# Performance work log

Measured on AMD Instinct MI355X. Metric: run time of the kernel, lower is better.

## Reference

```python
"""Hybrid YOCO-style decoder trunk: differential-attention layers, then dilated sliding-window layers that all read one shared K/V.

Inputs:  x (BATCH, SEQ, D_MODEL) float32 plus per-layer parameters (see setup_inputs).
Output:  (BATCH, SEQ, D_MODEL) residual stream after DEPTH layers.

Layers 0..N_A-1 : pre-RMSNorm -> causal differential attention (QK-norm, rotary) -> residual;
                  pre-RMSNorm -> squared-ReLU MLP -> residual.
After layer N_A-1 (including its MLP) one K/V set for all three dilation groups is projected
from the residual stream (RMSNorm, k-norm, rotary on k) and reused by every later layer.
Layers N_A..DEPTH-1 : pre-RMSNorm -> own query projection -> three head groups of causal dilated
                  sliding-window attention, (window, dilation) = (128,1), (512,4), (2048,16),
                  keys gathered by stride; the per-head outputs of the groups are mixed with weights
                  proportional to their softmax denominators -> output projection -> residual;
                  pre-RMSNorm -> squared-ReLU MLP -> residual.
"""
import math
import jax, jax.numpy as jnp
from jax import lax

D_MODEL = 1024
BATCH = 8
SEQ = 2048
DEPTH = 4

HEAD_DIM = 64
N_A_LAYERS = DEPTH // 2
N_B_LAYERS = DEPTH - N_A_LAYERS
DIFF_HEADS = D_MODEL // (2 * HEAD_DIM)
DIL_GROUPS = ((128, 1), (512, 4), (2048, 16))
N_GROUPS = len(DIL_GROUPS)
DIL_HEADS = D_MODEL // HEAD_DIM
D_FF = 4 * D_MODEL
ROPE_THETA = 10000.0
BLOCK = 128
LAM_STD = 0.1
EPS = 1e-6


def rms_norm(x, gain):
    xf = x.astype(jnp.float32)
    y = xf * lax.rsqrt(jnp.mean(xf * xf, axis=-1, keepdims=True) + EPS)
    return (y * gain.astype(jnp.float32)).astype(x.dtype)


def rope_tables(seq, dim):
    inv = 1.0 / (ROPE_THETA ** (jnp.arange(0, dim, 2, dtype=jnp.float32) / dim))
    ang = jnp.arange(seq, dtype=jnp.float32)[:, None] * inv[None, :]
    return jnp.cos(ang), jnp.sin(ang)


def apply_rope(x, cos, sin):
    d2 = x.shape[-1] // 2
    x1, x2 = x[..., :d2], x[..., d2:]
    c = cos[None, :, None, :].astype(x.dtype)
    s = sin[None, :, None, :].astype(x.dtype)
    return jnp.concatenate([x1 * c - x2 * s, x2 * c + x1 * s], axis=-1)


def squared_relu_mlp(x, gain, w_up, w_down):
    h = rms_norm(x, gain)
    return jnp.square(jax.nn.relu(h @ w_up)) @ w_down


def diff_attention(h, w_qkv, q_gain, k_gain, lam_q1, lam_k1, lam_q2, lam_k2, sub_gain, lam_init, cos, sin):
    '''Causal differential attention. h: (B,S,D_MODEL) -> (B,S,D_MODEL) before output projection.'''
    B, S, _ = h.shape
    H, D = DIFF_HEADS, HEAD_DIM
    q, k, v = jnp.split(h @ w_qkv, 3, axis=-1)
    q = apply_rope(rms_norm(q.reshape(B, S, 2 * H, D), q_gain), cos, sin).reshape(B, S, H, 2, D)
    k = apply_rope(rms_norm(k.reshape(B, S, 2 * H, D), k_gain), cos, sin).reshape(B, S, H, 2, D)
    v = v.reshape(B, S, H, 2 * D)
    f32 = jnp.float32
    lam = (jnp.exp(jnp.sum(lam_q1.astype(f32) * lam_k1.astype(f32)))
           - jnp.exp(jnp.sum(lam_q2.astype(f32) * lam_k2.astype(f32))) + lam_init)
    scale = D ** -0.5
    outs = []
    for i in range(S // BLOCK):
        n_k = (i + 1) * BLOCK
        q_blk = q[:, i * BLOCK:n_k]
        s = jnp.einsum('bqhcd,bkhcd->bhcqk', q_blk, k[:, :n_k]).astype(f32) * scale
        qpos = i * BLOCK + jnp.arange(BLOCK)
        kpos = jnp.arange(n_k)
        s = jnp.where(kpos[None, :] <= qpos[:, None], s, -jnp.inf)
        p = jax.nn.softmax(s, axis=-1)
        a = p[:, :, 0] - lam * p[:, :, 1]
        outs.append(jnp.einsum('bhqk,bkhe->bqhe', a.astype(v.dtype), v[:, :n_k]))
    o = jnp.concatenate(outs, axis=1)
    o = rms_norm(o, sub_gain) * (1.0 - lam_init)
    return o.reshape(B, S, H * 2 * D)


def dilated_group_attention(q, k, v, window, dilation):
    '''Causal dilated sliding window: query t attends t - j*dilation, j = 0..window/dilation.
    q,k,v: (B,S,H,D). Returns output (B,S,H,D) float32 and log-denominator (B,S,H) float32.'''
    B, S, H, D = q.shape
    r = dilation
    L = S // r
    span = window // dilation
    nb = -(-L // BLOCK)
    Lp = nb * BLOCK
    Z = B * r

    def to_sub(a):
        a = a.reshape(B, L, r, H, D).transpose(0, 2, 1, 3, 4).reshape(Z, L, H, D)
        return jnp.pad(a, ((0, 0), (0, Lp - L), (0, 0), (0, 0)))

    def with_prev(a):
        a = jnp.pad(a, ((0, 0), (BLOCK, 0), (0, 0), (0, 0))).reshape(Z, nb + 1, BLOCK, H, D)
        return jnp.concatenate([a[:, :-1], a[:, 1:]], axis=2)

    qb = to_sub(q).reshape(Z, nb, BLOCK, H, D)
    kb = with_prev(to_sub(k))
    vb = with_prev(to_sub(v))
    s = jnp.einsum('znqhd,znkhd->znhqk', qb, kb).astype(jnp.float32) * (D ** -0.5)
    blk = jnp.arange(nb)[:, None, None] * BLOCK
    qi = blk + jnp.arange(BLOCK)[None, :, None]
    kj = blk - BLOCK + jnp.arange(2 * BLOCK)[None, None, :]
    dist = qi - kj
    valid = (dist >= 0) & (dist <= span) & (kj >= 0)
    s = jnp.where(valid[None, :, None], s, -jnp.inf)
    m = jnp.max(s, axis=-1, keepdims=True)
    p = jnp.exp(s - m)
    den = jnp.sum(p, axis=-1)
    o = jnp.einsum('znhqk,znkhd->znqhd', p.astype(vb.dtype), vb).astype(jnp.float32)
    o = o / jnp.transpose(den, (0, 1, 3, 2))[..., None]
    lse = jnp.transpose(m[..., 0] + jnp.log(den), (0, 1, 3, 2))
    o = o.reshape(Z, Lp, H, D)[:, :L].reshape(B, r, L, H, D).transpose(0, 2, 1, 3, 4).reshape(B, S, H, D)
    lse = lse.reshape(Z, Lp, H)[:, :L].reshape(B, r, L, H).transpose(0, 2, 1, 3).reshape(B, S, H)
    return o, lse


def shared_kv(x, kv_norm, kv_w, kv_k_gain, cos, sin):
    '''One K/V for all dilation groups, computed once. Returns k, v: (B,S,G,H,D).'''
    B, S, _ = x.shape
    G, H, D = N_GROUPS, DIL_HEADS, HEAD_DIM
    k, v = jnp.split(rms_norm(x, kv_norm) @ kv_w, 2, axis=-1)
    k = rms_norm(k.reshape(B, S, G, H, D), kv_k_gain[:, None, :])
    k = apply_rope(k.reshape(B, S, G * H, D), cos, sin).reshape(B, S, G, H, D)
    return k, v.reshape(B, S, G, H, D)


def dilated_mixer(x, norm_gain, w_q, q_gain, w_o, k_sh, v_sh, cos, sin):
    B, S, _ = x.shape
    G, H, D = N_GROUPS, DIL_HEADS, HEAD_DIM
    q = rms_norm(rms_norm(x, norm_gain) @ w_q, jnp.ones((), x.dtype)).reshape(B, S, G, H, D) if False else (rms_norm(x, norm_gain) @ w_q).reshape(B, S, G, H, D)
    q = rms_norm(q, q_gain[:, None, :])
    q = apply_rope(q.reshape(B, S, G * H, D), cos, sin).reshape(B, S, G, H, D)
    outs, lses = [], []
    for g, (window, dilation) in enumerate(DIL_GROUPS):
        o_g, lse_g = dilated_group_attention(q[:, :, g], k_sh[:, :, g], v_sh[:, :, g], window, dilation)
        outs.append(o_g)
        lses.append(lse_g)
    wts = jax.nn.softmax(jnp.stack(lses, axis=0), axis=0)
    o = jnp.sum(wts[..., None] * jnp.stack(outs, axis=0), axis=0)
    return o.astype(x.dtype).reshape(B, S, H * D) @ w_o


def setup_inputs(seed: int = 0) -> dict:
    key = jax.random.key(seed)
    ks = jax.random.split(key, 21)
    f32 = jnp.float32
    nA, nB, G, D = N_A_LAYERS, N_B_LAYERS, N_GROUPS, HEAD_DIM

    def w(k, shape, fan_in):
        return jax.random.normal(k, shape, f32) * (fan_in ** -0.5)

    def gain(k, shape):
        return 1.0 + 0.02 * jax.random.normal(k, shape, f32)

    return {
        'x': jax.random.normal(ks[0], (BATCH, SEQ, D_MODEL), f32),
        'a_norm': gain(ks[1], (nA, D_MODEL)),
        'a_w_qkv': w(ks[2], (nA, D_MODEL, 3 * D_MODEL), D_MODEL),
        'a_q_gain': gain(ks[3], (nA, D)),
        'a_k_gain': gain(ks[4], (nA, D)),
        'a_lam_q1': LAM_STD * jax.random.normal(ks[5], (nA, D), f32),
        'a_lam_k1': LAM_STD * jax.random.normal(ks[6], (nA, D), f32),
        'a_lam_q2': LAM_STD * jax.random.normal(ks[7], (nA, D), f32),
        'a_lam_k2': LAM_STD * jax.random.normal(ks[8], (nA, D), f32),
        'a_sub_gain': gain(ks[9], (nA, 2 * D)),
        'a_w_o': w(ks[10], (nA, D_MODEL, D_MODEL), D_MODEL),
        'kv_norm': gain(ks[11], (D_MODEL,)),
        'kv_w': w(ks[12], (D_MODEL, 2 * G * DIL_HEADS * D), D_MODEL),
        'kv_k_gain': gain(ks[13], (G, D)),
        'b_norm': gain(ks[14], (nB, D_MODEL)),
        'b_w_q': w(ks[15], (nB, D_MODEL, G * DIL_HEADS * D), D_MODEL),
        'b_q_gain': gain(ks[16], (nB, G, D)),
        'b_w_o': w(ks[17], (nB, DIL_HEADS * D, D_MODEL), DIL_HEADS * D),
        'm_norm': gain(ks[18], (DEPTH, D_MODEL)),
        'm_w_up': w(ks[19], (DEPTH, D_MODEL, D_FF), D_MODEL),
        'm_w_down': w(ks[20], (DEPTH, D_FF, D_MODEL), D_FF),
    }


def reference(x, a_norm, a_w_qkv, a_q_gain, a_k_gain, a_lam_q1, a_lam_k1, a_lam_q2, a_lam_k2,
              a_sub_gain, a_w_o, kv_norm, kv_w, kv_k_gain, b_norm, b_w_q, b_q_gain, b_w_o,
              m_norm, m_w_up, m_w_down):
    S = x.shape[1]
    cos, sin = rope_tables(S, HEAD_DIM)
    k_sh, v_sh = None, None
    for layer in range(DEPTH):
        if layer < N_A_LAYERS:
            lam_init = 0.8 - 0.6 * math.exp(-0.3 * layer)
            h = rms_norm(x, a_norm[layer])
            att = diff_attention(h, a_w_qkv[layer], a_q_gain[layer], a_k_gain[layer],
                                 a_lam_q1[layer], a_lam_k1[layer], a_lam_q2[layer], a_lam_k2[layer],
                                 a_sub_gain[layer], lam_init, cos, sin)
            x = x + att @ a_w_o[layer]
        else:
            if layer == N_A_LAYERS:
                k_sh, v_sh = shared_kv(x, kv_norm, kv_w, kv_k_gain, cos, sin)
            bl = layer - N_A_LAYERS
            x = x + dilated_mixer(x, b_norm[bl], b_w_q[bl], b_q_gain[bl], b_w_o[bl], k_sh, v_sh, cos, sin)
        x = x + squared_relu_mlp(x, m_norm[layer], m_w_up[layer], m_w_down[layer])
    return x
```

## Files before the change

kernel.hip:

```cpp
#include <hip/hip_runtime.h>
#include <cstdio>
#include <cstdint>

namespace pg8 {
#define PG8_LAS __attribute__((address_space(3)))
typedef unsigned short bf16_t;
typedef short bf16x8 __attribute__((ext_vector_type(8)));
typedef float f32x4 __attribute__((ext_vector_type(4)));
typedef unsigned u32x4 __attribute__((ext_vector_type(4)));
constexpr int BM = 256, BK = 64, HALF = 128, HTB = HALF * BK * 2  , STAGE_BYTES = 8 * HTB, NXCD = 8, WGM = 8;

__host__ __device__ __forceinline__ int lds_byte(int r, int c) { const int st = (r >> 4) * 2 + (c >> 5), rr = r & 15, cc = c & 31, ob = rr * 64 + cc * 2; return st * 1024 + (ob ^ (((ob >> 9) & 1) << 5)); }
__host__ __device__ __forceinline__ void stage_rc(int b, int& R, int& C) { const int st = b / 1024, sb = b % 1024, swz = sb ^ (((sb >> 9) & 1) << 5); R = (st >> 1) * 16 + swz / 64; C = (st & 1) * 32 + (swz % 64) / 2; }
__host__ __device__ __forceinline__ int perm32(int rho) { const int n = rho >> 4, i = rho & 15; return 8 * (i >> 2) + 4 * n + (i & 3); }

struct Unit { int pm, pn; };
struct Gemm { const bf16_t* A; const bf16_t* Bt; int M, N, K; const bf16_t* A2; const bf16_t* Bt2; int pn_split; };

struct StaticOrder {
    int nM, nN, nwg, G, c;
    __host__ __device__ void init(int M, int N, int G_, int c_) { nM = M / BM; nN = N / BM; nwg = nM * nN; G = G_; c = c_; }
    __host__ __device__ bool next(int i, Unit& u) const {
        const long L = (long)i * G + c; if (L >= nwg) return false;
        int wgid = (int)L; { const int q = nwg / NXCD, r = nwg % NXCD, xcd = wgid % NXCD, off = wgid / NXCD; wgid = (xcd < r ? xcd * (q + 1) : r * (q + 1) + (xcd - r) * q) + off; }
        const int nig = WGM * nN, gid = wgid / nig, fm = gid * WGM, gsz = (nM - fm) < WGM ? (nM - fm) : WGM;
        u.pm = fm + ((wgid % nig) % gsz); u.pn = (wgid % nig) / gsz; return true;
    }
    __device__ __forceinline__ void a_ready(const Unit&) const {}
    __device__ __forceinline__ void done(const Unit&) const {}
};

struct GroupOrder {
    int nN, nwg, G, c;
    __host__ __device__ void init(int M, int N, int G_, int c_) { nN = N / BM; nwg = (M / BM) * nN; G = G_; c = c_; }
    __host__ __device__ bool next(int i, Unit& u) const {
        const long T = (long)i * G + c; if (T >= nwg) return false;
        const int t = (int)T, r = t & 31, x = (t >> 5) & 7, uu = r + 32 * (t >> 8);
        u.pm = 8 * x + (uu & 7); u.pn = uu >> 3; return true;
    }
    __device__ __forceinline__ void a_ready(const Unit&) const {}
    __device__ __forceinline__ void done(const Unit&) const {}
};


__device__ __forceinline__ unsigned cvt_pk_bf16(float lo, float hi) { unsigned r; asm volatile("v_cvt_pk_bf16_f32 %0, %1, %2" : "=v"(r) : "v"(lo), "v"(hi)); return r; }
constexpr int MROWS = 16384;
constexpr float RMS_EPS = 1e-6f;
#define EPI_G __attribute__((address_space(1)))
#define EPI_ROW(ai, m) (u.pm * BM + (ai) * HALF + wr * 64 + (m) * 16 + fr)
__device__ __forceinline__ float xsum_16_32(float s) {
    { auto r = __builtin_amdgcn_permlane16_swap(__float_as_uint(s), __float_as_uint(s), false, false); s = __uint_as_float(r[0]) + __uint_as_float(r[1]); }
    { auto r = __builtin_amdgcn_permlane32_swap(__float_as_uint(s), __float_as_uint(s), false, false); s = __uint_as_float(r[0]) + __uint_as_float(r[1]); }
    return s;
}
__device__ __forceinline__ void row_rs8(float (&rs)[8], const float* planes, int row0  , int fq) {
    f32x4 pr[8];
#pragma unroll
    for (int g = 0; g < 8; ++g) pr[g] = *(const EPI_G f32x4*)(planes + ((size_t)fq * MROWS + row0 + (g >> 2) * HALF + (g & 3) * 16) * 4);
#pragma unroll
    for (int g = 0; g < 8; ++g) { float s = (pr[g][0] + pr[g][1]) + (pr[g][2] + pr[g][3]); s = xsum_16_32(s); rs[g] = __builtin_amdgcn_rsqf(s * (1.0f / 1024.0f) + RMS_EPS); }
}
constexpr int RSC_OFF = 131072 + 4096, RSC_TAG = RSC_OFF + 1024;
__device__ __forceinline__ void rs_clear(PG8_LAS unsigned char* lds, int wr, int wc, int lane) { if (wc == 0 && lane == 0) *(PG8_LAS int*)(lds + RSC_TAG + wr * 4) = -1; }
__device__ __forceinline__ void rs_get(float (&rs)[8], PG8_LAS unsigned char* lds, const float* planes, int pm, int row0, int wr, int wc, int fr, int fq) {
    const int tag = __builtin_amdgcn_readfirstlane(*(const PG8_LAS int*)(lds + RSC_TAG + wr * 4));
    PG8_LAS f32x4* c = (PG8_LAS f32x4*)(lds + RSC_OFF + (wr * 16 + fr) * 32);
    if (tag == pm) { const f32x4 a = c[0], b = c[1]; rs[0] = a[0]; rs[1] = a[1]; rs[2] = a[2]; rs[3] = a[3]; rs[4] = b[0]; rs[5] = b[1]; rs[6] = b[2]; rs[7] = b[3]; }
    else { row_rs8(rs, planes, row0, fq);
        if (wc == 0) { if (fq == 0) { c[0] = (f32x4){rs[0], rs[1], rs[2], rs[3]}; c[1] = (f32x4){rs[4], rs[5], rs[6], rs[7]}; }
            asm volatile("s_waitcnt lgkmcnt(0)" ::: "memory");
            if (fr == 0 && fq == 0) *(PG8_LAS int*)(lds + RSC_TAG + wr * 4) = pm; } }
}
struct EpiHead {
    static constexpr bool PERM = true, AFTER_DRAIN = false;
    bf16_t* outkv; bf16_t* outq; size_t sec_stride; int nk, nv; const float* gaink; const float* gainq; int dil, qg0;
    const float* rsp; const float* cs;
    int bsl = 16;
    __device__ __forceinline__ void operator()(const f32x4 (&acc)[2][2][4][2], const Unit& u, int wr, int wc, int fr, int fq, PG8_LAS unsigned char* lds) const {
        const int sec = u.pn >> 2, tcol = (u.pn & 3) * 256 + wc * 64, sq = sec - nk - nv;
        const int mode = sec < nk ? 1 : (sq < 0 ? 0 : 2);
        bf16_t* O = sq < 0 ? outkv + (size_t)sec * sec_stride : outq + (size_t)sq * sec_stride;
        const float* gain = sq < 0 ? gaink + 64 * sec : gainq + 64 * sq;
        const int hd = (u.pn & 3) * 4 + wc; const int grp_ = dil ? (sec < nk ? sec : (sq < 0 ? sec - nk : qg0 + sq)) : 0; const int rsh_ = 2 * grp_, lsh_ = 11 - rsh_, cmask_ = (1 << rsh_) - 1;
#define EPI_HM(row_) (O + ((((size_t)((row_) >> 11) * bsl + hd) << 11) + ((((row_) & 2047) & cmask_) << lsh_) + (((row_) & 2047) >> rsh_)) * 64 + 8 * fq)
        const int row0 = EPI_ROW(0, 0);
        float rs[8]; rs_get(rs, lds, rsp, u.pm, row0, wr, wc, fr, fq);
        if (mode != 0) {
            const float qs = mode == 2 ? 0.125f * 1.4426950408889634f : 1.0f;
            f32x4 ccN[2], scN[2], g1[2], g2[2];
#pragma unroll
            for (int n = 0; n < 2; ++n) { const float* ct0 = cs + (size_t)(row0 & 2047) * 32 + 8 * fq; ccN[n] = *(const EPI_G f32x4*)(ct0 + 4 * n); scN[n] = *(const EPI_G f32x4*)(ct0 + 2048 * 32 + 4 * n);
// ... 198 lines not shown
        if (!has_next) break;
#pragma unroll
        for (int a = 0; a < 2; ++a)
#pragma unroll
            for (int b = 0; b < 2; ++b)
#pragma unroll
                for (int m = 0; m < 4; ++m)
#pragma unroll
                    for (int n = 0; n < 2; ++n) acc[a][b][m][n] = (f32x4){0.f, 0.f, 0.f, 0.f};
        cur = nxt; cA = nA; cB = nB; ++ui;
        if constexpr (ALIGN_EPI) { if (wr == 1) PG8_BAR; }
    }
    PG8_WAIT_V(0);
    if constexpr (!ALIGN_EPI) { if (wr == 0) PG8_BAR; }
    PG8_BAR;
    if constexpr (Epi::AFTER_DRAIN) { E.fused(acc, cur, wr, wc, fr, fq, lds, wid, lane); S.done(cur); }
#undef PG8_SA
#undef PG8_SB
#undef PG8_STAGE
#undef PG8_LDA
#undef PG8_LDB
#undef PG8_MMA
#undef PG8_WAIT_V
#undef PG8_WAIT_L
#undef PG8_BAR
#undef PG8_SCHED
}
}
#include <hip/hip_bf16.h>
#include <cmath>
namespace attn_body {
using bf16=__hip_bfloat16;
using bf16x8=__attribute__((ext_vector_type(8)))short;
using s16x4=__attribute__((ext_vector_type(4)))short;
using f32x16=__attribute__((ext_vector_type(16)))float;
using u32x4=__attribute__((ext_vector_type(4)))unsigned;
constexpr int BATCH=8,NHEAD=16,BSL=64,SEQ=2048,DM=64,DMT=1024;
constexpr int NW=8,QBLK=32,QB=QBLK*NW,KVBLK=64,NQB=SEQ/QB;
#define SBAR() __builtin_amdgcn_sched_barrier(0)
#define GASP __attribute__((address_space(1)))
constexpr int SHM_V=KVBLK*128*2, SHM_K=KVBLK*64*2;
constexpr int OST_PITCH=272, OST_WAVE=32*OST_PITCH;
constexpr int LDS_V=0, LDS_K=2*SHM_V, LDS_WS=LDS_K+2*SHM_K, LDS_OST=LDS_WS+NW*64*4, LDS_BYTES=LDS_OST+NW*OST_WAVE;
constexpr float THRL=8.f;
#define KSWZ(row,ch) ((row)*128+((((ch)^(((row)>>1)&7)))<<4))
__device__ __forceinline__ int v_st(int k,int c){const int kk=k;     return ((kk>>3)*4+(c>>5))*512+((kk&7)*32+(c&31))*2;}
__device__ __forceinline__ int v_rd_base(int lane){return ((lane&3)<<3)|(((lane>>2)&3)<<6)|(((lane>>4)&1)<<5)|(((lane>>5)&1)<<8);}
constexpr int v_rd_off(int d0,int ks,int half){return d0*512+ks*4096+half*2048;}
__device__ __forceinline__ int crow(int r,int hi){return (r&3)+8*(r>>2)+4*hi;}
typedef float f32x2_t __attribute__((ext_vector_type(2))); typedef __bf16 bf16x2_t __attribute__((ext_vector_type(2)));
__device__ __forceinline__ unsigned cvtpk_s(float lo,float hi){f32x2_t v={lo,hi};bf16x2_t b=__builtin_convertvector(v,bf16x2_t);return __builtin_bit_cast(unsigned,b);}
__device__ __forceinline__ unsigned cvtpk(float lo,float hi){unsigned r;asm volatile("v_cvt_pk_bf16_f32 %0, %1, %2":"=v"(r):"v"(lo),"v"(hi));return r;}
__device__ __forceinline__ bf16x8 ld8(const bf16*p){return *(const GASP bf16x8*)p;}
__device__ __forceinline__ void mask_tile(f32x16&p0,f32x16&p1,int dq){
  const float NEG=-__builtin_inff();
  #pragma unroll
  for(int r=0;r<16;++r){const int c=(r&3)+8*(r>>2); if(dq-c<0)p0[r]=NEG; if(dq-c-32<0)p1[r]=NEG;}
}
__device__ __forceinline__ void decideSM(const f32x16&p0,const f32x16&p1,float&m_reg,float&mn,float&alpha){
  float pmax=p0[0];
  #pragma unroll
  for(int r=1;r<16;++r)pmax=fmaxf(pmax,p0[r]);
  #pragma unroll
  for(int r=0;r<16;++r)pmax=fmaxf(pmax,p1[r]);
  {auto rr=__builtin_amdgcn_permlane32_swap(__float_as_uint(pmax),__float_as_uint(pmax),false,false);pmax=fmaxf(__uint_as_float(rr[0]),__uint_as_float(rr[1]));}
  const bool keep=__all((pmax-m_reg)<=THRL);
  mn=keep?m_reg:fmaxf(m_reg,pmax); alpha=__builtin_amdgcn_exp2f(m_reg-mn); m_reg=mn;
}
__device__ __forceinline__ void expall(f32x16&p0,f32x16&p1,float mn){
  #pragma unroll
  for(int r=0;r<16;++r)p0[r]=__builtin_amdgcn_exp2f(p0[r]-mn);
  #pragma unroll
  for(int r=0;r<16;++r)p1[r]=__builtin_amdgcn_exp2f(p1[r]-mn);
}
__device__ __forceinline__ void finishSM(const f32x16&p0,const f32x16&p1,float alpha,float&l_reg,bf16x8&pa0,bf16x8&pa1,bf16x8&pa2,bf16x8&pa3){
  float ps=0;
  #pragma unroll
  for(int r=0;r<16;++r)ps+=p0[r];
  #pragma unroll
  for(int r=0;r<16;++r)ps+=p1[r];
  {auto rr=__builtin_amdgcn_permlane32_swap(__float_as_uint(ps),__float_as_uint(ps),false,false);ps=__uint_as_float(rr[0])+__uint_as_float(rr[1]);}
  l_reg=l_reg*alpha+ps;
  #define PK8(P,B_,OUT) do{ u32x4 w={cvtpk(P[B_+0],P[B_+1]),cvtpk(P[B_+2],P[B_+3]),cvtpk(P[B_+4],P[B_+5]),cvtpk(P[B_+6],P[B_+7])}; OUT=*reinterpret_cast<bf16x8*>(&w); }while(0)
  PK8(p0,0,pa0);PK8(p0,8,pa1);PK8(p1,0,pa2);PK8(p1,8,pa3);
  #undef PK8
}
template<int KB> __device__ __forceinline__ void qkt(f32x16&p0,f32x16&p1,const char*K_lds,int r32,int hi,const bf16x8*qr,const f32x16&c0){
  p0=c0;p1=c0;
  #pragma unroll
  for(int d0=0;d0<4;++d0){const char*a=K_lds+KB*SHM_K+KSWZ(r32,d0*2+hi);
    const bf16x8 b0=*reinterpret_cast<const bf16x8*>(a);
    const bf16x8 b1=*reinterpret_cast<const bf16x8*>(a+32*128);
    p0=__builtin_amdgcn_mfma_f32_32x32x16_bf16(b0,qr[d0],p0,0,0,0);
    p1=__builtin_amdgcn_mfma_f32_32x32x16_bf16(b1,qr[d0],p1,0,0,0);}
}
typedef __attribute__((address_space(3))) const char* lds_cptr;
typedef short v4i16_t __attribute__((ext_vector_type(4)));
__device__ __forceinline__ s16x4 vtr(lds_cptr p){ return __builtin_bit_cast(s16x4,__builtin_amdgcn_ds_read_tr16_b64_v4i16((__attribute__((address_space(3))) v4i16_t*)p)); }
struct Seam{bf16x8 qr[4];bf16x8 st_v0,st_v1,st_k;};
struct Blk{int b,h,c,qb;};
#define WGBAR() asm volatile("s_waitcnt lgkmcnt(0)\n\ts_barrier":::"memory")
#define VMW() asm volatile("s_waitcnt vmcnt(0)":::"memory")
#define VMWN(n) asm volatile("s_waitcnt vmcnt(%0)"::"i"(n):"memory")
#define KSRC(k_) (K+(((long)(k_).b*BSL+2*(k_).h+(k_).c)*SEQ+krow)*DM+kch*8)
#define VSRC(k_) (V+(((long)(k_).b*BSL+2*(k_).h+(sc>>6))*SEQ+sr)*DM+(sc&63))
#define QSRC(k_) (Q+(((long)(k_).b*BSL+2*(k_).h+(k_).c)*SEQ+(k_).qb*QB+wid*QBLK+r32)*DM+hi*8)
#define SLOAD(Kp,Vp,k0) do{S.st_v0=ld8((Vp)+(long)(k0)*DM);S.st_v1=ld8((Vp)+(long)((k0)+32)*DM);S.st_k=ld8((Kp)+(long)(k0)*DM);}while(0)
#define SWRITE_K(bf) do{*(bf16x8*)(K_lds+(bf)*SHM_K+kws)=S.st_k;}while(0)
#define SWRITE_V(bf) do{*(bf16x8*)(V_lds+(bf)*SHM_V+vst0)=S.st_v0;*(bf16x8*)(V_lds+(bf)*SHM_V+vst1)=S.st_v1;}while(0)
__device__ __forceinline__ void dv_prime(const Blk cur,const bf16*Q,const bf16*K,const bf16*V,char*lds,Seam&S,int tid){
  const int wid=__builtin_amdgcn_readfirstlane(tid>>6),lane=tid&63,r32=lane&31,hi=lane>>5;
  const int krow=tid>>3,kch=tid&7,sr=tid>>4,sc=(tid&15)*8,kws=KSWZ(krow,kch); char*K_lds=lds+LDS_K;
  const bf16*qs=QSRC(cur);
  #pragma unroll
  for(int d0=0;d0<4;++d0)S.qr[d0]=ld8(qs+d0*16);
  SLOAD(KSRC(cur),VSRC(cur),0); VMW(); SWRITE_K(0);
  WGBAR();
}
__device__ __forceinline__ void dv_block(const Blk cur,const Blk nxt,const bf16*Q,const bf16*K,const bf16*V,unsigned short*Oo,float lam,char*lds,Seam&S,int tid){
  const int wid=__builtin_amdgcn_readfirstlane(tid>>6),lane=tid&63,r32=lane&31,hi=lane>>5;
  const int P0=cur.qb*QB, NT=(P0+QB)/KVBLK;
  const int qlo=P0+wid*QBLK, qm=qlo+r32-4*hi;
  char*V_lds=lds+LDS_V; char*K_lds=lds+LDS_K;
  float m_ref=0.f,l_reg=0; f32x16 negm=f32x16{}; asm volatile("":"+v"(negm)); f32x16 o[4]; o[0]=f32x16{};o[1]=f32x16{};o[2]=f32x16{};o[3]=f32x16{};
  const int krow=tid>>3,kch=tid&7,sr=tid>>4,sc=(tid&15)*8,kws=KSWZ(krow,kch),vst0=v_st(sr,sc),vst1=v_st(32+sr,sc);
  const lds_cptr vb0=(lds_cptr)V_lds+v_rd_base(lane);
  const bf16*Kt=KSRC(cur); const bf16*Vt=VSRC(cur);
  #define RESC(a) do{ if(__any((a)<1.f)){ _Pragma("unroll") for(int d_=0;d_<4;++d_) _Pragma("unroll") for(int r=0;r<16;++r)o[d_][r]*=(a); } }while(0)
  #define MASKT(P0_,P1_,t) do{ const int kb_=(t)*KVBLK; if(kb_+KVBLK-1>qlo)mask_tile(P0_,P1_,qm-kb_); }while(0)
  f32x16 pA0,pA1,pB0,pB1; float mnA,mnB,alA,alB; bf16x8 pa0,pa1,pa2,pa3;
  s16x4 vl0,vl1,vl2,vl3,vh0,vh1,vh2,vh3;
  #define VRDK(VB,i,L,H) do{ L=vtr(vb0+((VB)*SHM_V+v_rd_off((i)&3,(i)>>2,0))); H=vtr(vb0+((VB)*SHM_V+v_rd_off((i)&3,(i)>>2,1))); }while(0)
  #define VFRG(L,H) (bf16x8){L[0],L[1],L[2],L[3],H[0],H[1],H[2],H[3]}
  #define PIN(x) asm volatile("":"+v"(x))
  #define GAP(VB,i,PA,L,H,nL,nH,X,B,EXON,mn_) do{ o[(i)&3]=__builtin_amdgcn_mfma_f32_32x32x16_bf16(VFRG(L,H),PA,o[(i)&3],0,0,0); if((i)+3<16){VRDK(VB,(i)+3,nL,nH);} \
    if(EXON){ X[B]=__builtin_amdgcn_exp2f(X[B]-(mn_)); X[B+1]=__builtin_amdgcn_exp2f(X[B+1]-(mn_)); PIN(X); } SBAR(); }while(0)
  #define PV_PRE(VB) do{ VRDK(VB,0,vl0,vh0); VRDK(VB,1,vl1,vh1); VRDK(VB,2,vl2,vh2); }while(0)
  #define PV_RUN(VB,X0,X1,EXON,mn_) do{ SBAR(); \
    GAP(VB,0,pa0,vl0,vh0,vl3,vh3,X0,0,EXON,mn_);  GAP(VB,1,pa0,vl1,vh1,vl0,vh0,X0,2,EXON,mn_);  GAP(VB,2,pa0,vl2,vh2,vl1,vh1,X0,4,EXON,mn_);  GAP(VB,3,pa0,vl3,vh3,vl2,vh2,X0,6,EXON,mn_); \
    GAP(VB,4,pa1,vl0,vh0,vl3,vh3,X0,8,EXON,mn_);  GAP(VB,5,pa1,vl1,vh1,vl0,vh0,X0,10,EXON,mn_); GAP(VB,6,pa1,vl2,vh2,vl1,vh1,X0,12,EXON,mn_); GAP(VB,7,pa1,vl3,vh3,vl2,vh2,X0,14,EXON,mn_); \
    GAP(VB,8,pa2,vl0,vh0,vl3,vh3,X1,0,EXON,mn_);  GAP(VB,9,pa2,vl1,vh1,vl0,vh0,X1,2,EXON,mn_);  GAP(VB,10,pa2,vl2,vh2,vl1,vh1,X1,4,EXON,mn_); GAP(VB,11,pa2,vl3,vh3,vl2,vh2,X1,6,EXON,mn_); \
    GAP(VB,12,pa3,vl0,vh0,vl3,vh3,X1,8,EXON,mn_); GAP(VB,13,pa3,vl1,vh1,vl0,vh0,X1,10,EXON,mn_); GAP(VB,14,pa3,vl2,vh2,vl1,vh1,X1,12,EXON,mn_); GAP(VB,15,pa3,vl3,vh3,vl2,vh2,X1,14,EXON,mn_); }while(0)
  #define MFG(VB,i,PA,L,H,nL,nH) do{ o[(i)&3]=__builtin_amdgcn_mfma_f32_32x32x16_bf16(VFRG(L,H),PA,o[(i)&3],0,0,0); if((i)+3<16){VRDK(VB,(i)+3,nL,nH);} }while(0)
  #define MX3(a,b,c) __builtin_fmaxf(__builtin_fmaxf((a),(b)),(c))
  #define PV_RUN2(VB,X0,X1,alX) do{ float a_,b_,dl_; bool keep_; SBAR(); \
    MFG(VB,0,pa0,vl0,vh0,vl3,vh3); a_=MX3(X0[0],X0[1],X1[0]); b_=MX3(X0[2],X0[3],X1[1]); a_=MX3(a_,X1[2],X1[3]); a_=MX3(a_,X0[4],X0[5]); PIN(a_); PIN(b_); SBAR(); \
    MFG(VB,1,pa0,vl1,vh1,vl0,vh0); b_=MX3(b_,X0[6],X0[7]); a_=MX3(a_,X1[4],X1[5]); b_=MX3(b_,X1[6],X1[7]); a_=MX3(a_,X0[8],X0[9]); PIN(a_); PIN(b_); SBAR(); \
    MFG(VB,2,pa0,vl2,vh2,vl1,vh1); b_=MX3(b_,X0[10],X0[11]); a_=MX3(a_,X1[8],X1[9]); b_=MX3(b_,X1[10],X1[11]); a_=MX3(a_,X0[12],X0[13]); PIN(a_); PIN(b_); SBAR(); \
    MFG(VB,3,pa0,vl3,vh3,vl2,vh2); b_=MX3(b_,X0[14],X0[15]); a_=MX3(a_,X1[12],X1[13]); b_=MX3(b_,X1[14],X1[15]); a_=__builtin_fmaxf(a_,b_); PIN(a_); SBAR(); \
    MFG(VB,4,pa1,vl0,vh0,vl3,vh3); { auto rr_=__builtin_amdgcn_permlane32_swap(__float_as_uint(a_),__float_as_uint(a_),false,false); a_=__builtin_fmaxf(__uint_as_float(rr_[0]),__uint_as_float(rr_[1])); } keep_=__all(a_<=THRL); dl_=keep_?0.f:__builtin_fmaxf(a_,0.f); alX=__builtin_amdgcn_exp2f(-dl_); m_ref+=dl_; PIN(alX); SBAR(); \
    if(!keep_){ _Pragma("unroll") for(int r=0;r<16;++r){X0[r]-=dl_;X1[r]-=dl_;} _Pragma("unroll") for(int r=0;r<16;++r)negm[r]=-m_ref; asm volatile("":"+v"(negm)); } SBAR(); \
    MFG(VB,5,pa1,vl1,vh1,vl0,vh0); X0[0]=__builtin_amdgcn_exp2f(X0[0]); X0[1]=__builtin_amdgcn_exp2f(X0[1]); X0[2]=__builtin_amdgcn_exp2f(X0[2]); PIN(X0); SBAR(); \
    MFG(VB,6,pa1,vl2,vh2,vl1,vh1); X0[3]=__builtin_amdgcn_exp2f(X0[3]); X0[4]=__builtin_amdgcn_exp2f(X0[4]); X0[5]=__builtin_amdgcn_exp2f(X0[5]); PIN(X0); SBAR(); \
    MFG(VB,7,pa1,vl3,vh3,vl2,vh2); X0[6]=__builtin_amdgcn_exp2f(X0[6]); X0[7]=__builtin_amdgcn_exp2f(X0[7]); X0[8]=__builtin_amdgcn_exp2f(X0[8]); PIN(X0); SBAR(); \
    MFG(VB,8,pa2,vl0,vh0,vl3,vh3); X0[9]=__builtin_amdgcn_exp2f(X0[9]); X0[10]=__builtin_amdgcn_exp2f(X0[10]); X0[11]=__builtin_amdgcn_exp2f(X0[11]); PIN(X0); SBAR(); \
    MFG(VB,9,pa2,vl1,vh1,vl0,vh0); X0[12]=__builtin_amdgcn_exp2f(X0[12]); X0[13]=__builtin_amdgcn_exp2f(X0[13]); X0[14]=__builtin_amdgcn_exp2f(X0[14]); PIN(X0); SBAR(); \
    MFG(VB,10,pa2,vl2,vh2,vl1,vh1); X0[15]=__builtin_amdgcn_exp2f(X0[15]); X1[0]=__builtin_amdgcn_exp2f(X1[0]); X1[1]=__builtin_amdgcn_exp2f(X1[1]); PIN(X0); PIN(X1); SBAR(); \
    MFG(VB,11,pa2,vl3,vh3,vl2,vh2); X1[2]=__builtin_amdgcn_exp2f(X1[2]); X1[3]=__builtin_amdgcn_exp2f(X1[3]); X1[4]=__builtin_amdgcn_exp2f(X1[4]); PIN(X1); SBAR(); \
    MFG(VB,12,pa3,vl0,vh0,vl3,vh3); X1[5]=__builtin_amdgcn_exp2f(X1[5]); X1[6]=__builtin_amdgcn_exp2f(X1[6]); X1[7]=__builtin_amdgcn_exp2f(X1[7]); PIN(X1); SBAR(); \
    MFG(VB,13,pa3,vl1,vh1,vl0,vh0); X1[8]=__builtin_amdgcn_exp2f(X1[8]); X1[9]=__builtin_amdgcn_exp2f(X1[9]); X1[10]=__builtin_amdgcn_exp2f(X1[10]); PIN(X1); SBAR(); \
    MFG(VB,14,pa3,vl2,vh2,vl1,vh1); X1[11]=__builtin_amdgcn_exp2f(X1[11]); X1[12]=__builtin_amdgcn_exp2f(X1[12]); X1[13]=__builtin_amdgcn_exp2f(X1[13]); PIN(X1); SBAR(); \
    MFG(VB,15,pa3,vl3,vh3,vl2,vh2); X1[14]=__builtin_amdgcn_exp2f(X1[14]); X1[15]=__builtin_amdgcn_exp2f(X1[15]); PIN(X1); SBAR(); }while(0)
  SWRITE_V(0); SBAR();
  SLOAD(Kt,Vt,KVBLK);
  SBAR(); qkt<0>(pA0,pA1,K_lds,r32,hi,S.qr,negm);
  MASKT(pA0,pA1,0);
  { float pm_=pA0[0];
    #pragma unroll
    for(int r=1;r<16;++r)pm_=fmaxf(pm_,pA0[r]);
    #pragma unroll
    for(int r=0;r<16;++r)pm_=fmaxf(pm_,pA1[r]);
    {auto rr=__builtin_amdgcn_permlane32_swap(__float_as_uint(pm_),__float_as_uint(pm_),false,false);pm_=fmaxf(__uint_as_float(rr[0]),__uint_as_float(rr[1]));}
    m_ref=pm_; alA=1.f; expall(pA0,pA1,pm_);
    #pragma unroll
    for(int r=0;r<16;++r)negm[r]=-m_ref;
    asm volatile("":"+v"(negm)); }
  VMW(); SWRITE_V(1); SWRITE_K(1);
  WGBAR();
  #define HALF_STEP(PX0,PX1,mnX,alX,PY0,PY1,alY,t,KB,VB,SB) do{ \
    if((t)+1<NT){ SLOAD(Kt,Vt,((t)+1)*KVBLK); } \
    SBAR(); qkt<KB>(PX0,PX1,K_lds,r32,hi,S.qr,negm); \
    finishSM(PY0,PY1,alY,l_reg,pa0,pa1,pa2,pa3); SBAR(); \
    PV_PRE(VB); SBAR(); MASKT(PX0,PX1,(t)); \
    PV_RUN2(VB,PX0,PX1,alX); \
    if((t)+1<NT){ VMW(); SWRITE_K(SB); }       \
    WGBAR(); \
    if((t)+1<NT){ SWRITE_V(SB); }               \
    RESC(alX); }while(0)
  for(int t=1;t+1<NT;t+=2){
    HALF_STEP(pB0,pB1,mnB,alB,pA0,pA1,alA,t,1,0,0);
    HALF_STEP(pA0,pA1,mnA,alA,pB0,pB1,alB,t+1,0,1,1);
  }
  SBAR(); qkt<1>(pB0,pB1,K_lds,r32,hi,S.qr,negm); SBAR();
  { const bf16*Kn=KSRC(nxt); const bf16*Vn=VSRC(nxt); SLOAD(Kn,Vn,0); SBAR();
    const bf16*qs=QSRC(nxt);
    #pragma unroll
    for(int d0=0;d0<4;++d0)S.qr[d0]=ld8(qs+d0*16); }
  SBAR();
  finishSM(pA0,pA1,alA,l_reg,pa0,pa1,pa2,pa3); SBAR();
  PV_PRE(0); SBAR(); MASKT(pB0,pB1,NT-1);
  PV_RUN2(0,pB0,pB1,alB); WGBAR(); RESC(alB);
  finishSM(pB0,pB1,alB,l_reg,pa0,pa1,pa2,pa3); SBAR(); PV_PRE(1); PV_RUN(1,pB0,pB1,false,mnB);
  SBAR(); VMWN(4); SWRITE_K(0); SBAR();
  { char*stgw=lds+LDS_OST+wid*OST_WAVE; char*stg=stgw+r32*OST_PITCH+hi*8; const float rl=__builtin_amdgcn_rcpf(l_reg);
    typedef unsigned u32x2_t __attribute__((ext_vector_type(2)));
    if(cur.c==0){
      #pragma unroll
      for(int d0=0;d0<4;++d0){
        #pragma unroll
        for(int g=0;g<4;++g){ u32x2_t w; w.x=cvtpk_s(o[d0][4*g]*rl,o[d0][4*g+1]*rl); w.y=cvtpk_s(o[d0][4*g+2]*rl,o[d0][4*g+3]*rl); *(u32x2_t*)(stg+d0*64+g*16)=w; } }
    } else {
      const float nl=-lam*rl; float ss=0.f;
      #pragma unroll
      for(int d0=0;d0<4;++d0){
        #pragma unroll
        for(int g=0;g<4;++g){ const u32x2_t w=*(const u32x2_t*)(stg+d0*64+g*16);
          const float a0=fmaf(o[d0][4*g],nl,__uint_as_float(w.x<<16)),a1=fmaf(o[d0][4*g+1],nl,__uint_as_float(w.x&0xffff0000u)),a2=fmaf(o[d0][4*g+2],nl,__uint_as_float(w.y<<16)),a3=fmaf(o[d0][4*g+3],nl,__uint_as_float(w.y&0xffff0000u));
          o[d0][4*g]=a0;o[d0][4*g+1]=a1;o[d0][4*g+2]=a2;o[d0][4*g+3]=a3; ss=fmaf(a0,a0,ss);ss=fmaf(a1,a1,ss);ss=fmaf(a2,a2,ss);ss=fmaf(a3,a3,ss); } }
      {auto rr=__builtin_amdgcn_permlane32_swap(__float_as_uint(ss),__float_as_uint(ss),false,false);ss=__uint_as_float(rr[0])+__uint_as_float(rr[1]);}
      const float rn=__builtin_amdgcn_rsqf(ss*(1.0f/128.0f)+1e-6f);
      #pragma unroll
      for(int d0=0;d0<4;++d0){
        #pragma unroll
        for(int g=0;g<4;++g){ u32x2_t w; w.x=cvtpk_s(o[d0][4*g]*rn,o[d0][4*g+1]*rn); w.y=cvtpk_s(o[d0][4*g+2]*rn,o[d0][4*g+3]*rn); *(u32x2_t*)(stg+d0*64+g*16)=w; } }
      asm volatile("s_waitcnt lgkmcnt(0)":::"memory");
      unsigned short*Ow=Oo+((size_t)cur.b*SEQ+P0+wid*QBLK)*DMT+cur.h*128;
      #pragma unroll
      for(int i=0;i<8;++i){ const int row=i*4+(lane>>4),ch=lane&15; const u32x4 v=*(const u32x4*)(stgw+row*OST_PITCH+ch*16);
        *(GASP u32x4*)(Ow+(size_t)row*DMT+ch*8)=v; }
    } }
  WGBAR();
  #undef RESC
  #undef MASKT
  #undef HALF_STEP
  #undef VRDK
  #undef VFRG
  #undef PIN
  #undef GAP
  #undef PV_PRE
  #undef PV_RUN2
  #undef MFG
  #undef MX3
  #undef PV_RUN
}
#undef KSRC
#undef VSRC
#undef QSRC
#undef SLOAD
#undef SWRITE_K
#undef SWRITE_V
// ... 460 lines not shown
                pg8::Gemm g{XB, (const bf16*)(wsp + WB_Q01_L3), M, 2 * D, D, nullptr, nullptr, 1 << 20}; pg8::GroupOrder S; S.init(M, 2 * D, G, eff);
                pg8::EpiHead E{nullptr, (bf16*)dout, SEC32, 0, 0, nullptr, INP(16) + 3 * 64, 1, 0, RS, ROPE};
                pg8::gemm_phase<pg8::EpiHead, pg8::GroupOrder, true, true>(L + RING_OFF, g, S, E);
            }
        } else if (kind == 8) {
            const int grp = st - 1;
            if (grp == 1) {
                pg8::Gemm g{XB, (const bf16*)(wsp + (lay == 2 ? WB_B : WB_Q2_L3)), M, D, D, nullptr, nullptr, 1 << 20}; pg8::GroupOrder S; S.init(M, D, G, eff);
                pg8::EpiHead E{nullptr, (bf16*)dout, SEC32, 0, 0, nullptr, INP(16) + (l * 3 + 2) * 64, 1, 2, RS, ROPE};
                pg8::gemm_phase<pg8::EpiHead, pg8::GroupOrder, true, true>(L + RING_OFF, g, S, E);
            }
            const bf16* Qg = (const bf16*)dout + (size_t)(grp == 1 ? 1 : 0) * SEC32;
            const bf16* Kg = (const bf16*)(wsp + WS_KV) + (size_t)grp * SEC32; const bf16* Vg = Kg + 3 * SEC32;
            bf16* OR = (bf16*)(wsp + WS_ORUN);
            if (lay == 2 && grp == 0 && (eff >> 5) < 4) EV_WAIT(1);
            dil2::phase(Qg, Kg, Vg, OR, LSE, OR, LSE, grp, L + RING_OFF, L + DILSC_OFF, eff, G, wave, lane);
            if (grp == 2) { if (lay == 2) EV_WAIT(2); else EV_WAIT(4);
                const int li = lay;
                conv_job<false>(INP(17) + (size_t)l * D * D, D, 0, D, D, nullptr, 0, 1.0f, (bf16*)(wsp + WB_B), 0, scr, gw, NGW, lane);
                conv_job<false>(INP(19) + (size_t)li * D * FF, FF, 0, FF, D, INP(18) + li * D, 1023, 1.0f, (bf16*)(wsp + WB_UP), 0, scr, (gw + 512) % NGW, NGW, lane);
                if (lay == 2) {
                    conv_job<false>(INP(20) + (size_t)li * FF * D, D, 0, D, FF / 2, nullptr, 0, 1.0f, (bf16*)(wsp + WB_DN), 0, scr, gw, NGW, lane);
                    conv_job<false>(INP(20) + (size_t)li * FF * D + (size_t)(FF / 2) * D, D, 0, D, FF / 2, nullptr, 0, 1.0f, (bf16*)(wsp + WB_DN + 4 * MiB), 0, scr, gw, NGW, lane);
                } else
                    conv_job<false>(INP(20) + (size_t)li * FF * D, D, 0, D, FF, nullptr, 0, 1.0f, (bf16*)(wsp + WB_DN), 0, scr, gw, NGW, lane);
            }
        } else if (kind == 2) {
            const bool down = isB ? st >= 6 : st == 4;
            const bool last = ph == NPHASE - 1;
            const bf16* A1; const bf16* B1; int Kd = D;
            if (!isB)          { A1 = down ? (const bf16*)(wsp + WS_H) : (const bf16*)(wsp + WS_OO); B1 = (const bf16*)(wla + (down ? WA_DN : WA_O)); Kd = down ? FF : D; }
            else if (!down)    { A1 = (const bf16*)(wsp + WS_ORUN); B1 = (const bf16*)(wsp + WB_B); }
            else if (lay == 2) { A1 = (const bf16*)dout; B1 = (const bf16*)(wsp + WB_DN + (st == 8 ? 4 * MiB : 0)); Kd = FF / 2; }
            else               { A1 = (const bf16*)(wsp + WS_H3); B1 = (const bf16*)(wsp + WB_DN); Kd = FF; }
            const float* basef = (lay == 0 && !down) ? INP(0) : nullptr;
            pg8::Gemm g{A1, B1, M, D, Kd, nullptr, nullptr, 1 << 20}; pg8::GroupOrder S; S.init(M, D, G, eff);
            const bool half_a = lay == 2 && st == 6, half_b = lay == 2 && st == 8;
            bf16* T = (bf16*)(wsp + WS_ORUN);
            pg8::EpiRes E{basef, half_b ? T : XB, last ? (float*)dout : nullptr, last ? nullptr : (half_a ? T : XB), half_a ? nullptr : RS};
            pg8::gemm_phase<pg8::EpiRes, pg8::GroupOrder, true, true>(L + RING_OFF, g, S, E);
            if (ph == 10) { EV_WAIT(0);
                conv_job<true>(INP(12), 6 * D, 0, 6 * D, D, INP(11), 1023, 1.0f, (bf16*)(wsp + WB_KVW), 0, scr, gw, NGW, lane);
                conv_job<true>(INP(15), 3 * D, 0, 2 * D, D, INP(14), 1023, 1.0f, (bf16*)(wsp + WB_Q01_L2), 0, scr, (gw + 1024) % NGW, NGW, lane);
                conv_job<true>(INP(15), 3 * D, 2 * D, D, D, INP(14), 1023, 1.0f, (bf16*)(wsp + WB_B), 0, scr, (gw + 1536) % NGW, NGW, lane);
            } else if (ph == 19) { EV_WAIT(3);
                conv_job<true>(INP(15) + (size_t)D * 3 * D, 3 * D, 0, 2 * D, D, INP(14) + D, 1023, 1.0f, (bf16*)(wsp + WB_Q01_L3), 0, scr, gw, NGW, lane);
                conv_job<true>(INP(15) + (size_t)D * 3 * D, 3 * D, 2 * D, D, D, INP(14) + D, 1023, 1.0f, (bf16*)(wsp + WB_Q2_L3), 0, scr, (gw + 1024) % NGW, NGW, lane);
            }
        } else if (kind == 3) {
            const bf16* B1; bf16* Ho; int Nn = FF;
            if (!isB)          { B1 = (const bf16*)(wla + WA_UP); Ho = (bf16*)(wsp + WS_H); }
            else if (lay == 2) { B1 = (const bf16*)(wsp + WB_UP) + (st == 7 ? (size_t)(FF / 2) * D : 0); Ho = (bf16*)dout; Nn = FF / 2; }
            else               { B1 = (const bf16*)(wsp + WB_UP); Ho = (bf16*)(wsp + WS_H3); }
            pg8::Gemm g{XB, B1, M, Nn, D, nullptr, nullptr, 1 << 20}; pg8::GroupOrder S; S.init(M, Nn, G, eff);
            pg8::EpiRelu2 E{Ho, Nn, RS, 0};
            pg8::gemm_phase<pg8::EpiRelu2, pg8::GroupOrder, true, true>(L + RING_OFF, g, S, E);
        } else if (kind == 5) {
            const float lam_init = 0.8f - 0.6f * __expf(-0.3f * (float)l);
            const float a1 = wave_sum_dpp(((const GAS float*)INP(5))[l * 64 + lane] * ((const GAS float*)INP(6))[l * 64 + lane]), a2 = wave_sum_dpp(((const GAS float*)INP(7))[l * 64 + lane] * ((const GAS float*)INP(8))[l * 64 + lane]);
            const float lam = __expf(a1) - __expf(a2) + lam_init;
            attn_body::diff_attn_phase<8>((char*)lds + RING_OFF, (const attn_body::bf16*)(wsp + WS_QA), (const attn_body::bf16*)(wsp + WS_KA), (const attn_body::bf16*)(wsp + WS_VA), (attn_body::bf16*)(wsp + WS_O0), (attn_body::bf16*)(wsp + WS_O1), (bf16*)(wsp + WS_OO), lam, eff, G);
        } else if (kind == 4) {
            for (int la = 0; la < 2; ++la) {
                unsigned char* wbase = wsp + WS_W + (size_t)la * WA_LAYER;
                const float lam_init = 0.8f - 0.6f * __expf(-0.3f * (float)la);
                const float* wqkv = INP(2) + (size_t)la * D * 3 * D;
                conv_job<true>(wqkv, 3 * D, D, 2 * D, D, INP(1) + la * D, 1023, 1.0f, (bf16*)(wbase + WA_KVQ), 0, scr, gw, NGW, lane);
                conv_job<true>(wqkv, 3 * D, 0, D, D, INP(1) + la * D, 1023, 1.0f, (bf16*)(wbase + WA_KVQ), 2 * D, scr, (gw + 1024) % NGW, NGW, lane);
                conv_job<false>(INP(10) + (size_t)la * D * D, D, 0, D, D, INP(9) + la * 128, 127, 1.0f - lam_init, (bf16*)(wbase + WA_O), 0, scr, (gw + 1536) % NGW, NGW, lane);
                conv_job<false>(INP(19) + (size_t)la * D * FF, FF, 0, FF, D, INP(18) + la * D, 1023, 1.0f, (bf16*)(wbase + WA_UP), 0, scr, gw, NGW, lane);
                conv_job<false>(INP(20) + (size_t)la * FF * D, D, 0, D, FF, nullptr, 0, 1.0f, (bf16*)(wbase + WA_DN), 0, scr, gw, NGW, lane);
            }
            const float* xin_ = INP(0);
            for (int m = gw; m < M; m += 4 * NGW) {
                f32x4 v[4][4]; float s[4];
#pragma unroll
                for (int k = 0; k < 4; ++k) { const int mk = m + k * NGW < M ? m + k * NGW : m; const GAS f32x4* xr = (const GAS f32x4*)(xin_ + (size_t)mk * D) + lane;
#pragma unroll
                    for (int j = 0; j < 4; ++j) v[k][j] = xr[64 * j]; }
#pragma unroll
                for (int k = 0; k < 4; ++k) { float s_ = 0.f;
#pragma unroll
                    for (int j = 0; j < 4; ++j) s_ += (v[k][j].x * v[k][j].x + v[k][j].y * v[k][j].y) + (v[k][j].z * v[k][j].z + v[k][j].w * v[k][j].w);
                    s[k] = s_; }
#pragma unroll
                for (int k = 0; k < 4; ++k) s[k] = wave_sum_dpp(s[k]);
#pragma unroll
                for (int k = 0; k < 4; ++k) { const int mk = m + k * NGW; if (mk < M) {
                    GAS unsigned long long* o8 = (GAS unsigned long long*)(XB + (size_t)mk * D) + lane;
#pragma unroll
                    for (int j = 0; j < 4; ++j) o8[64 * j] = (unsigned long long)pk2(v[k][j].x, v[k][j].y) | ((unsigned long long)pk2(v[k][j].z, v[k][j].w) << 32);
                    if (lane < 16) ((GAS float*)RS)[((size_t)(lane >> 2) * M + mk) * 4 + (lane & 3)] = lane == 0 ? s[k] : 0.f; } }
            }
            for (int idx = gw * 64 + lane; idx < SEQ * 32; idx += NGW * 64) {
                const int t = idx >> 5, i = idx & 31;
                const float ang = (float)t * rope_inv(i);
                float sn, cs; sincos_f(ang, sn, cs);
                ((GAS float*)ROPE)[idx] = cs; ((GAS float*)ROPE)[SEQ * 32 + idx] = sn;
            }
        }
        if (ph != NPHASE - 1) {
            const unsigned GLOBAL_SEAMS = (1u << 0) | (1u << 10) | (1u << 14) | (1u << 19) | (1u << 23);
            const unsigned EV_SEAMS = (1u << 5) | (1u << 11) | (1u << 13) | (1u << 18) | (1u << 22);
            if ((EV_SEAMS >> ph) & 1u) { asm volatile("s_waitcnt vmcnt(0)" ::: "memory"); __syncthreads();
                if (tid == 0) (void)xb_add((unsigned*)(ctl + CW_EV) + 64 * (ph == 5 ? 0 : ph == 11 ? 1 : ph == 13 ? 2 : ph == 18 ? 3 : 4), 1u); }
            const unsigned OCT_SEAMS = (1u << 1) | (1u << 6) | (1u << 12) | (1u << 13) | (1u << 20) | (1u << 21) | (1u << 22);
            const unsigned QUAD_SEAMS = (1u << 3) | (1u << 4) | (1u << 8) | (1u << 9) | (1u << 15) | (1u << 16) | (1u << 17) | (1u << 18) | (1u << 24) | (1u << 25);
// ... 40 lines not shown
```

Measured before the change: 2.268 ms.

## Prefetch K fragments early, use 32-bit load offsets, reorder up-projection tiles

In the differential-attention loop, the first half of the next K tile's LDS fragments is now loaded into registers right after the barrier, so the following QK^T MFMAs can start without waiting on LDS reads. Global Q/K/V loads now use a uniform base pointer plus a per-lane 32-bit offset, which is meant to cut 64-bit address arithmetic. The up-projection GEMM uses a new contiguous N-tile mapping in GroupOrder, which changes which output tiles run concurrently. The costs are more live VGPRs, which could lower occupancy, and a different cache-reuse pattern for the up-projection weights. The Gemm struct also gains fields (krot, wt, wctr, wtarget) that nothing in the shown code uses.

```diff
diff --git a/kernel.hip b/kernel.hip
--- a/kernel.hip
+++ b/kernel.hip
@@ -15,7 +15,7 @@
 __host__ __device__ __forceinline__ int perm32(int rho) { const int n = rho >> 4, i = rho & 15; return 8 * (i >> 2) + 4 * n + (i & 3); }
 
 struct Unit { int pm, pn; };
-struct Gemm { const bf16_t* A; const bf16_t* Bt; int M, N, K; const bf16_t* A2; const bf16_t* Bt2; int pn_split; };
+struct Gemm { const bf16_t* A; const bf16_t* Bt; int M, N, K; const bf16_t* A2; const bf16_t* Bt2; int pn_split; int krot, wt; const unsigned* wctr; unsigned wtarget; };
 
 struct StaticOrder {
     int nM, nN, nwg, G, c;
@@ -31,12 +31,12 @@
 };
 
 struct GroupOrder {
-    int nN, nwg, G, c;
-    __host__ __device__ void init(int M, int N, int G_, int c_) { nN = N / BM; nwg = (M / BM) * nN; G = G_; c = c_; }
+    int nN, nwg, G, c, contig;
+    __host__ __device__ void init(int M, int N, int G_, int c_, int contig_ = 0) { nN = N / BM; nwg = (M / BM) * nN; G = G_; c = c_; contig = contig_; }
     __host__ __device__ bool next(int i, Unit& u) const {
         const long T = (long)i * G + c; if (T >= nwg) return false;
         const int t = (int)T, r = t & 31, x = (t >> 5) & 7, uu = r + 32 * (t >> 8);
-        u.pm = 8 * x + (uu & 7); u.pn = uu >> 3; return true;
+        u.pm = 8 * x + (uu & 7); u.pn = contig ? (r >> 3) * (nN >> 2) + (t >> 8) : uu >> 3; return true;
     }
     __device__ __forceinline__ void a_ready(const Unit&) const {}
     __device__ __forceinline__ void done(const Unit&) const {}
@@ -341,6 +341,7 @@
 __device__ __forceinline__ unsigned cvtpk_s(float lo,float hi){f32x2_t v={lo,hi};bf16x2_t b=__builtin_convertvector(v,bf16x2_t);return __builtin_bit_cast(unsigned,b);}
 __device__ __forceinline__ unsigned cvtpk(float lo,float hi){unsigned r;asm volatile("v_cvt_pk_bf16_f32 %0, %1, %2":"=v"(r):"v"(lo),"v"(hi));return r;}
 __device__ __forceinline__ bf16x8 ld8(const bf16*p){return *(const GASP bf16x8*)p;}
+__device__ __forceinline__ bf16x8 ld8o(const bf16*ubase,unsigned off){return *(const GASP bf16x8*)((const GASP char*)ubase+(size_t)(off*2u));}
 __device__ __forceinline__ void mask_tile(f32x16&p0,f32x16&p1,int dq){
   const float NEG=-__builtin_inff();
   #pragma unroll
@@ -374,6 +375,22 @@
   PK8(p0,0,pa0);PK8(p0,8,pa1);PK8(p1,0,pa2);PK8(p1,8,pa3);
   #undef PK8
 }
+template<int KB> __device__ __forceinline__ void kpre(bf16x8(&kp)[4],const char*K_lds,int r32,int hi){
+  #pragma unroll
+  for(int d0=0;d0<2;++d0){const char*a=K_lds+KB*SHM_K+KSWZ(r32,d0*2+hi); kp[2*d0]=*reinterpret_cast<const bf16x8*>(a); kp[2*d0+1]=*reinterpret_cast<const bf16x8*>(a+32*128);}
+}
+template<int KB> __device__ __forceinline__ void qkt_pre(f32x16&p0,f32x16&p1,const char*K_lds,int r32,int hi,const bf16x8*qr,const f32x16&c0,const bf16x8(&kp)[4]){
+  p0=__builtin_amdgcn_mfma_f32_32x32x16_bf16(kp[0],qr[0],c0,0,0,0);
+  p1=__builtin_amdgcn_mfma_f32_32x32x16_bf16(kp[1],qr[0],c0,0,0,0);
+  p0=__builtin_amdgcn_mfma_f32_32x32x16_bf16(kp[2],qr[1],p0,0,0,0);
+  p1=__builtin_amdgcn_mfma_f32_32x32x16_bf16(kp[3],qr[1],p1,0,0,0);
+  #pragma unroll
+  for(int d0=2;d0<4;++d0){const char*a=K_lds+KB*SHM_K+KSWZ(r32,d0*2+hi);
+    const bf16x8 b0=*reinterpret_cast<const bf16x8*>(a);
+    const bf16x8 b1=*reinterpret_cast<const bf16x8*>(a+32*128);
+    p0=__builtin_amdgcn_mfma_f32_32x32x16_bf16(b0,qr[d0],p0,0,0,0);
+    p1=__builtin_amdgcn_mfma_f32_32x32x16_bf16(b1,qr[d0],p1,0,0,0);}
+}
 template<int KB> __device__ __forceinline__ void qkt(f32x16&p0,f32x16&p1,const char*K_lds,int r32,int hi,const bf16x8*qr,const f32x16&c0){
   p0=c0;p1=c0;
   #pragma unroll
@@ -391,18 +408,19 @@
 #define WGBAR() asm volatile("s_waitcnt lgkmcnt(0)\n\ts_barrier":::"memory")
 #define VMW() asm volatile("s_waitcnt vmcnt(0)":::"memory")
 #define VMWN(n) asm volatile("s_waitcnt vmcnt(%0)"::"i"(n):"memory")
-#define KSRC(k_) (K+(((long)(k_).b*BSL+2*(k_).h+(k_).c)*SEQ+krow)*DM+kch*8)
-#define VSRC(k_) (V+(((long)(k_).b*BSL+2*(k_).h+(sc>>6))*SEQ+sr)*DM+(sc&63))
-#define QSRC(k_) (Q+(((long)(k_).b*BSL+2*(k_).h+(k_).c)*SEQ+(k_).qb*QB+wid*QBLK+r32)*DM+hi*8)
-#define SLOAD(Kp,Vp,k0) do{S.st_v0=ld8((Vp)+(long)(k0)*DM);S.st_v1=ld8((Vp)+(long)((k0)+32)*DM);S.st_k=ld8((Kp)+(long)(k0)*DM);}while(0)
+#define KSRC(k_) (K+(((long)(k_).b*BSL+2*(k_).h+(k_).c)*SEQ)*DM)
+#define VSRC(k_) (V+(((long)(k_).b*BSL+2*(k_).h)*SEQ)*DM)
+#define QSRC(k_) (Q+(((long)(k_).b*BSL+2*(k_).h+(k_).c)*SEQ+(k_).qb*QB)*DM)
+#define SLOAD(Kp,Vp,k0) do{S.st_v0=ld8o((Vp)+(long)(k0)*DM,voff);S.st_v1=ld8o((Vp)+(long)((k0)+32)*DM,voff);S.st_k=ld8o((Kp)+(long)(k0)*DM,koff);}while(0)
 #define SWRITE_K(bf) do{*(bf16x8*)(K_lds+(bf)*SHM_K+kws)=S.st_k;}while(0)
-#define SWRITE_V(bf) do{*(bf16x8*)(V_lds+(bf)*SHM_V+vst0)=S.st_v0;*(bf16x8*)(V_lds+(bf)*SHM_V+vst1)=S.st_v1;}while(0)
+#define SWRITE_V(bf) do{*(bf16x8*)(V_lds+(bf)*SHM_V+vst0)=S.st_v0;*(bf16x8*)(V_lds+(bf)*SHM_V+vst0+8192)=S.st_v1;}while(0)
 __device__ __forceinline__ void dv_prime(const Blk cur,const bf16*Q,const bf16*K,const bf16*V,char*lds,Seam&S,int tid){
   const int wid=__builtin_amdgcn_readfirstlane(tid>>6),lane=tid&63,r32=lane&31,hi=lane>>5;
   const int krow=tid>>3,kch=tid&7,sr=tid>>4,sc=(tid&15)*8,kws=KSWZ(krow,kch); char*K_lds=lds+LDS_K;
+  const unsigned koff=(unsigned)(krow*DM+kch*8),voff=(unsigned)(((sc>>6)*SEQ+sr)*DM+(sc&63)),qoff=(unsigned)((wid*QBLK+r32)*DM+hi*8);
   const bf16*qs=QSRC(cur);
   #pragma unroll
-  for(int d0=0;d0<4;++d0)S.qr[d0]=ld8(qs+d0*16);
+  for(int d0=0;d0<4;++d0)S.qr[d0]=ld8o(qs+d0*16,qoff);
   SLOAD(KSRC(cur),VSRC(cur),0); VMW(); SWRITE_K(0);
   WGBAR();
 }
@@ -412,7 +430,8 @@
   const int qlo=P0+wid*QBLK, qm=qlo+r32-4*hi;
   char*V_lds=lds+LDS_V; char*K_lds=lds+LDS_K;
   float m_ref=0.f,l_reg=0; f32x16 negm=f32x16{}; asm volatile("":"+v"(negm)); f32x16 o[4]; o[0]=f32x16{};o[1]=f32x16{};o[2]=f32x16{};o[3]=f32x16{};
-  const int krow=tid>>3,kch=tid&7,sr=tid>>4,sc=(tid&15)*8,kws=KSWZ(krow,kch),vst0=v_st(sr,sc),vst1=v_st(32+sr,sc);
+  const int krow=tid>>3,kch=tid&7,sr=tid>>4,sc=(tid&15)*8,kws=KSWZ(krow,kch),vst0=v_st(sr,sc);
+  const unsigned koff=(unsigned)(krow*DM+kch*8),voff=(unsigned)(((sc>>6)*SEQ+sr)*DM+(sc&63)),qoff=(unsigned)((wid*QBLK+r32)*DM+hi*8);
   const lds_cptr vb0=(lds_cptr)V_lds+v_rd_base(lane);
   const bf16*Kt=KSRC(cur); const bf16*Vt=VSRC(cur);
   #define RESC(a) do{ if(__any((a)<1.f)){ _Pragma("unroll") for(int d_=0;d_<4;++d_) _Pragma("unroll") for(int r=0;r<16;++r)o[d_][r]*=(a); } }while(0)
@@ -466,25 +485,26 @@
     asm volatile("":"+v"(negm)); }
   VMW(); SWRITE_V(1); SWRITE_K(1);
   WGBAR();
+  bf16x8 kp[4]; kpre<1>(kp,K_lds,r32,hi);
   #define HALF_STEP(PX0,PX1,mnX,alX,PY0,PY1,alY,t,KB,VB,SB) do{ \
     if((t)+1<NT){ SLOAD(Kt,Vt,((t)+1)*KVBLK); } \
-    SBAR(); qkt<KB>(PX0,PX1,K_lds,r32,hi,S.qr,negm); \
+    SBAR(); qkt_pre<KB>(PX0,PX1,K_lds,r32,hi,S.qr,negm,kp); \
     finishSM(PY0,PY1,alY,l_reg,pa0,pa1,pa2,pa3); SBAR(); \
     PV_PRE(VB); SBAR(); MASKT(PX0,PX1,(t)); \
     PV_RUN2(VB,PX0,PX1,alX); \
     if((t)+1<NT){ VMW(); SWRITE_K(SB); }       \
     WGBAR(); \
-    if((t)+1<NT){ SWRITE_V(SB); }               \
+    if((t)+1<NT){ kpre<SB>(kp,K_lds,r32,hi); SWRITE_V(SB); }               \
     RESC(alX); }while(0)
   for(int t=1;t+1<NT;t+=2){
     HALF_STEP(pB0,pB1,mnB,alB,pA0,pA1,alA,t,1,0,0);
     HALF_STEP(pA0,pA1,mnA,alA,pB0,pB1,alB,t+1,0,1,1);
   }
-  SBAR(); qkt<1>(pB0,pB1,K_lds,r32,hi,S.qr,negm); SBAR();
+  SBAR(); qkt_pre<1>(pB0,pB1,K_lds,r32,hi,S.qr,negm,kp); SBAR();
   { const bf16*Kn=KSRC(nxt); const bf16*Vn=VSRC(nxt); SLOAD(Kn,Vn,0); SBAR();
     const bf16*qs=QSRC(nxt);
     #pragma unroll
-    for(int d0=0;d0<4;++d0)S.qr[d0]=ld8(qs+d0*16); }
+    for(int d0=0;d0<4;++d0)S.qr[d0]=ld8o(qs+d0*16,qoff); }
   SBAR();
   finishSM(pA0,pA1,alA,l_reg,pa0,pa1,pa2,pa3); SBAR();
   PV_PRE(0); SBAR(); MASKT(pB0,pB1,NT-1);
@@ -1051,7 +1071,7 @@
             if (!isB)          { B1 = (const bf16*)(wla + WA_UP); Ho = (bf16*)(wsp + WS_H); }
             else if (lay == 2) { B1 = (const bf16*)(wsp + WB_UP) + (st == 7 ? (size_t)(FF / 2) * D : 0); Ho = (bf16*)dout; Nn = FF / 2; }
             else               { B1 = (const bf16*)(wsp + WB_UP); Ho = (bf16*)(wsp + WS_H3); }
-            pg8::Gemm g{XB, B1, M, Nn, D, nullptr, nullptr, 1 << 20}; pg8::GroupOrder S; S.init(M, Nn, G, eff);
+            pg8::Gemm g{XB, B1, M, Nn, D, nullptr, nullptr, 1 << 20}; pg8::GroupOrder S; S.init(M, Nn, G, eff, 1);
             pg8::EpiRelu2 E{Ho, Nn, RS, 0};
             pg8::gemm_phase<pg8::EpiRelu2, pg8::GroupOrder, true, true>(L + RING_OFF, g, S, E);
         } else if (kind == 5) {
```

Result: no change. 2.266 ms (-0.1%).
